# Kernel optimization log

Measured on AMD Instinct MI355X. Metric: run time of the kernel, lower is better.

Reference implementation:

```python
"""Hybrid autoregressive decoder trunk with DEPTH layers.

Each layer has two residual sub-layers.

1. Mixing sub-layer. Pre-RMSNorm, then ONE combined input projection whose columns are split into:
   - q/k/v for sliding-window GQA (ALiBi, QK-norm, per-head sinks);
   - u/v for a chunked causal spatial-gating MLP (gMLP);
   - the input of an S5 complex-diagonal SSM followed by a GLU;
   - three per-channel branch-gate logits.
   The three branches run in parallel on the same normalised input. Each branch output is projected to D_MODEL,
   the projections are merged by sigmoid gates, and the merge passes through one output projection before
   being added to the residual stream.
2. Channel-mixing sub-layer. Pre-RMSNorm, then a gated MLP with a causal width-3 depthwise convolution over
   positions between the up-projection and the activation, added to the residual stream.

Input  x: (BATCH, SEQ, D_MODEL) float32.
Output:   (BATCH, SEQ, D_MODEL).
"""
import math
import jax, jax.numpy as jnp
from jax import lax

D_MODEL = 2048
BATCH = 2
SEQ = 8192
DEPTH = 2

N_Q_HEADS = 8
N_KV_HEADS = 2
HEAD_DIM = 128
Q_PER_KV = N_Q_HEADS // N_KV_HEADS
WINDOW = 128
ATTN_BLOCK = 128
ATTN_W = N_Q_HEADS * HEAD_DIM
KV_W = N_KV_HEADS * HEAD_DIM

SG_GROUPS = 4
SG_CHUNK = 128
SG_GROUP_CH = 128
SG_W = SG_GROUPS * SG_GROUP_CH

SSM_GROUP_CH = 16
SSM_GROUPS = 32
SSM_W = SSM_GROUPS * SSM_GROUP_CH
SSM_STATE = 64
DT_MIN = 0.001
DT_MAX = 0.1

N_BRANCH = 3
GATE_W = N_BRANCH * D_MODEL
SPLIT_POINTS = (
    ATTN_W,
    ATTN_W + KV_W,
    ATTN_W + 2 * KV_W,
    ATTN_W + 2 * KV_W + SG_W,
    ATTN_W + 2 * KV_W + 2 * SG_W,
    ATTN_W + 2 * KV_W + 2 * SG_W + SSM_W,
)
IN_W = SPLIT_POINTS[-1] + GATE_W

D_FF = 5632
CONV_W = 3
EPS = 1e-6


def rms_norm(x, g):
    xf = x.astype(jnp.float32)
    y = xf * lax.rsqrt(jnp.mean(xf * xf, axis=-1, keepdims=True) + EPS)
    return (y * g.astype(jnp.float32)).astype(x.dtype)


def layer_norm(x, g, b):
    xf = x.astype(jnp.float32)
    xc = xf - jnp.mean(xf, axis=-1, keepdims=True)
    var = jnp.mean(xc * xc, axis=-1, keepdims=True)
    y = xc * lax.rsqrt(var + EPS) * g.astype(jnp.float32) + b.astype(jnp.float32)
    return y.astype(x.dtype)


def alibi_slopes():
    return 2.0 ** (-8.0 * jnp.arange(1, N_Q_HEADS + 1, dtype=jnp.float32) / N_Q_HEADS)


def _with_prev_block(t):
    prev = jnp.pad(t, ((0, 0), (1, 0), (0, 0), (0, 0), (0, 0)))[:, :-1]
    return jnp.concatenate([prev, t], axis=2)


def sliding_window_attention(q, k, v, q_gain, k_gain, sinks):
    B, L = q.shape[0], q.shape[1]
    nb = L // ATTN_BLOCK
    q = rms_norm(q.reshape(B, nb, ATTN_BLOCK, N_KV_HEADS, Q_PER_KV, HEAD_DIM), q_gain)
    k = rms_norm(k.reshape(B, nb, ATTN_BLOCK, N_KV_HEADS, HEAD_DIM), k_gain)
    v = v.reshape(B, nb, ATTN_BLOCK, N_KV_HEADS, HEAD_DIM)
    kw = _with_prev_block(k)
    vw = _with_prev_block(v)
    s = jnp.einsum("bnqhgd,bnkhd->bhgnqk", q, kw,
                   preferred_element_type=jnp.float32) * (HEAD_DIM ** -0.5)
    q_idx = jnp.arange(ATTN_BLOCK) + ATTN_BLOCK
    k_idx = jnp.arange(2 * ATTN_BLOCK)
    dist = q_idx[:, None] - k_idx[None, :]
    k_abs = jnp.arange(nb)[:, None] * ATTN_BLOCK + k_idx[None, :] - ATTN_BLOCK
    valid = ((dist >= 0) & (dist < WINDOW))[None] & (k_abs >= 0)[:, None, :]
    slopes = alibi_slopes().reshape(N_KV_HEADS, Q_PER_KV, 1, 1, 1)
    s = s - slopes * dist.astype(jnp.float32)
    s = jnp.where(valid, s, -jnp.inf)
    sink = sinks.astype(jnp.float32).reshape(N_KV_HEADS, Q_PER_KV, 1, 1, 1)
    m = jnp.maximum(jnp.max(s, axis=-1, keepdims=True), sink)
    p = jnp.exp(s - m)
    probs = p / (jnp.sum(p, axis=-1, keepdims=True) + jnp.exp(sink - m))
    o = jnp.einsum("bhgnqk,bnkhd->bnqhgd", probs.astype(vw.dtype), vw)
    return o.reshape(B, L, ATTN_W)


def spatial_gating(z_u, z_v, ln_g, ln_b, w_s, b_s):
    B, L = z_u.shape[0], z_u.shape[1]
    nc = L // SG_CHUNK
    zv = layer_norm(z_v.reshape(B, nc, SG_CHUNK, SG_GROUPS, SG_GROUP_CH), ln_g, ln_b)
    w = w_s * jnp.tril(jnp.ones((SG_CHUNK, SG_CHUNK), dtype=w_s.dtype))
    mixed = jnp.einsum("gts,bnsgc->bntgc", w, zv) + b_s.T[:, :, None]
    return z_u * mixed.reshape(B, L, SG_W)


def s5_glu(u, a_re, a_im, log_dt, b_re, b_im, c_re, c_im, d_skip, w_glu, b_glu):
    B, L = u.shape[0], u.shape[1]
    f32 = jnp.float32
    uf = u.astype(f32).reshape(B, L, SSM_GROUPS, SSM_GROUP_CH)
    lam = lax.complex(a_re.astype(f32), a_im.astype(f32))
    dt = jnp.exp(log_dt.astype(f32))[:, None]
    a_bar = jnp.exp(lam * dt)
    b_mat = lax.complex(b_re.astype(f32), b_im.astype(f32))
    b_bar = ((a_bar - 1.0) / lam)[..., None] * b_mat
    bu = jnp.einsum("gpc,blgc->blgp", b_bar, uf.astype(jnp.complex64))
    a_seq = jnp.broadcast_to(a_bar, bu.shape)

    def combine(left, right):
        a1, x1 = left
        a2, x2 = right
        return a1 * a2, a2 * x1 + x2

    _, h = lax.associative_scan(combine, (a_seq, bu), axis=1)
    c_mat = lax.complex(c_re.astype(f32), c_im.astype(f32))
    y = jnp.real(jnp.einsum("gcp,blgp->blgc", c_mat, h))
    y = y + d_skip.astype(f32).reshape(SSM_GROUPS, SSM_GROUP_CH) * uf
    y = jax.nn.gelu(y.reshape(B, L, SSM_W))
    out = y * jax.nn.sigmoid(y @ w_glu.astype(f32) + b_glu.astype(f32))
    return out.astype(u.dtype)


def conv_ffn(h, w_up, conv_w, conv_b, w_down):
    L = h.shape[1]
    up = h @ w_up
    up_pad = jnp.pad(up, ((0, 0), (CONV_W - 1, 0), (0, 0)))
    conv = conv_b + conv_w[0] * up
    for lag in range(1, CONV_W):
        conv = conv + conv_w[lag] * up_pad[:, CONV_W - 1 - lag:CONV_W - 1 - lag + L]
    gate, val = jnp.split(conv, 2, axis=-1)
    return (jax.nn.gelu(gate) * val) @ w_down


def setup_inputs(seed: int = 0) -> dict:
    key = jax.random.key(seed)
    ks = jax.random.split(key, 32)
    f32 = jnp.float32

    def nrm(k, shape, scale):
        return scale * jax.random.normal(k, shape, f32)

    def gain(k, shape):
        return 1.0 + 0.02 * jax.random.normal(k, shape, f32)

    P = SSM_STATE
    n_idx = jnp.arange(P, dtype=f32)
    return {
        "x": nrm(ks[0], (BATCH, SEQ, D_MODEL), 1.0),
        "norm1_g": gain(ks[1], (DEPTH, D_MODEL)),
        "w_in": nrm(ks[2], (DEPTH, D_MODEL, IN_W), D_MODEL ** -0.5),
        "b_gate": nrm(ks[3], (DEPTH, GATE_W), 0.02),
        "q_norm_g": gain(ks[4], (DEPTH, HEAD_DIM)),
        "k_norm_g": gain(ks[5], (DEPTH, HEAD_DIM)),
        "attn_sinks": nrm(ks[6], (DEPTH, N_Q_HEADS), 0.5),
        "sg_ln_g": gain(ks[7], (DEPTH, SG_GROUPS, SG_GROUP_CH)),
        "sg_ln_b": nrm(ks[8], (DEPTH, SG_GROUPS, SG_GROUP_CH), 0.02),
        "sg_w": nrm(ks[9], (DEPTH, SG_GROUPS, SG_CHUNK, SG_CHUNK), 0.5 * SG_CHUNK ** -0.5),
        "sg_b": 1.0 + nrm(ks[10], (DEPTH, SG_GROUPS, SG_CHUNK), 0.02),
        "ssm_a_re": -0.5 + nrm(ks[11], (DEPTH, SSM_GROUPS, P), 0.01),
        "ssm_a_im": jnp.pi * n_idx + nrm(ks[12], (DEPTH, SSM_GROUPS, P), 0.01),
        "ssm_log_dt": jax.random.uniform(ks[13], (DEPTH, SSM_GROUPS), f32,
                                         math.log(DT_MIN), math.log(DT_MAX)),
        "ssm_b_re": nrm(ks[14], (DEPTH, SSM_GROUPS, P, SSM_GROUP_CH), (2 * SSM_GROUP_CH) ** -0.5),
        "ssm_b_im": nrm(ks[15], (DEPTH, SSM_GROUPS, P, SSM_GROUP_CH), (2 * SSM_GROUP_CH) ** -0.5),
        "ssm_c_re": nrm(ks[16], (DEPTH, SSM_GROUPS, SSM_GROUP_CH, P), (2 * P) ** -0.5),
        "ssm_c_im": nrm(ks[17], (DEPTH, SSM_GROUPS, SSM_GROUP_CH, P), (2 * P) ** -0.5),
        "ssm_d": nrm(ks[18], (DEPTH, SSM_W), 0.5),
        "ssm_w_glu": nrm(ks[19], (DEPTH, SSM_W, SSM_W), SSM_W ** -0.5),
        "ssm_b_glu": nrm(ks[20], (DEPTH, SSM_W), 0.02),
        "w_proj_attn": nrm(ks[21], (DEPTH, ATTN_W, D_MODEL), ATTN_W ** -0.5),
        "w_proj_sg": nrm(ks[22], (DEPTH, SG_W, D_MODEL), SG_W ** -0.5),
        "w_proj_ssm": nrm(ks[23], (DEPTH, SSM_W, D_MODEL), SSM_W ** -0.5),
        "w_out": nrm(ks[24], (DEPTH, D_MODEL, D_MODEL), D_MODEL ** -0.5),
        "norm2_g": gain(ks[25], (DEPTH, D_MODEL)),
        "ffn_w_up": nrm(ks[26], (DEPTH, D_MODEL, 2 * D_FF), D_MODEL ** -0.5),
        "ffn_conv_w": nrm(ks[27], (DEPTH, CONV_W, 2 * D_FF), CONV_W ** -0.5),
        "ffn_conv_b": nrm(ks[28], (DEPTH, 2 * D_FF), 0.02),
        "ffn_w_down": nrm(ks[29], (DEPTH, D_FF, D_MODEL), D_FF ** -0.5),
    }


def reference(x, norm1_g, w_in, b_gate, q_norm_g, k_norm_g, attn_sinks, sg_ln_g, sg_ln_b,
              sg_w, sg_b, ssm_a_re, ssm_a_im, ssm_log_dt, ssm_b_re, ssm_b_im, ssm_c_re,
              ssm_c_im, ssm_d, ssm_w_glu, ssm_b_glu, w_proj_attn, w_proj_sg, w_proj_ssm,
              w_out, norm2_g, ffn_w_up, ffn_conv_w, ffn_conv_b, ffn_w_down):
    B, L = x.shape[0], x.shape[1]
    for l in range(DEPTH):
        h = rms_norm(x, norm1_g[l])
        proj = h @ w_in[l]
        q, k, v, sg_u, sg_v, s_in, gates = jnp.split(proj, SPLIT_POINTS, axis=-1)
        y_attn = sliding_window_attention(q, k, v, q_norm_g[l], k_norm_g[l], attn_sinks[l])
        y_sg = spatial_gating(jax.nn.gelu(sg_u), jax.nn.gelu(sg_v),
                              sg_ln_g[l], sg_ln_b[l], sg_w[l], sg_b[l])
        y_ssm = s5_glu(s_in, ssm_a_re[l], ssm_a_im[l], ssm_log_dt[l], ssm_b_re[l], ssm_b_im[l],
                       ssm_c_re[l], ssm_c_im[l], ssm_d[l], ssm_w_glu[l], ssm_b_glu[l])
        g = jax.nn.sigmoid(gates + b_gate[l]).reshape(B, L, N_BRANCH, D_MODEL)
        merged = (g[:, :, 0] * (y_attn @ w_proj_attn[l])
                  + g[:, :, 1] * (y_sg @ w_proj_sg[l])
                  + g[:, :, 2] * (y_ssm @ w_proj_ssm[l]))
        x = x + merged @ w_out[l]
        x = x + conv_ffn(rms_norm(x, norm2_g[l]), ffn_w_up[l], ffn_conv_w[l],
                         ffn_conv_b[l], ffn_w_down[l])
    return x
```

## Files before the change

### kernel.hip

```cpp
#include <hip/hip_runtime.h>
#include <hip/hip_cooperative_groups.h>
#include <cstdio>
#include <cstdint>
#include <cmath>
namespace cg = cooperative_groups;
#ifndef REP_CONVERT
#define REP_CONVERT 1
#endif
#ifndef REP_SSM
#define REP_SSM 1
#endif
#ifndef REP_ATT
#define REP_ATT 1
#endif
#ifndef MK_MULTI
#define MK_MULTI 0
#endif
namespace pg8 {
#define PG8_LAS __attribute__((address_space(3)))
typedef unsigned short bf16_t;
typedef short bf16x8 __attribute__((ext_vector_type(8)));
typedef float f32x4 __attribute__((ext_vector_type(4)));
typedef unsigned u32x4 __attribute__((ext_vector_type(4)));
constexpr int BM = 256, BK = 64, HALF = 128, HTB = HALF * BK * 2  , STAGE_BYTES = 8 * HTB, NXCD = 8, WGM = 8;
// ... 466 lines not shown
    }
    __syncthreads();
}

__device__ __forceinline__ void sg_unit(LAS unsigned char* lds, const bf16_t* PROJ, bf16_t* YCAT, const float* lng, const float* lnb, const float* sgw, const float* sgb, int unit, int tid, int wave, int lane) {
    const int g = unit & 3, ch = (unit >> 2) & 63, b = unit >> 8;
    const int t0 = b * SEQ + ch * 128;
    LAS bf16_t* Zt = (LAS bf16_t*)lds; LAS float* st = (LAS float*)(lds + 34816);
    const bf16_t* zv = PROJ + (size_t)t0 * INW + 2048 + g * 128;
    {
        const int c16 = tid & 15;
#pragma unroll
        for (int pass = 0; pass < 4; ++pass) {
            const int r = (tid >> 4) + 32 * pass;
            f32x4 v0, v1; pg8::unpack8(*(const u32x4*)(zv + (size_t)r * INW + 8 * c16), v0, v1);
            float sm = (v0[0] + v0[1]) + (v0[2] + v0[3]) + (v1[0] + v1[1]) + (v1[2] + v1[3]);
            sm += __shfl_xor(sm, 1); sm += __shfl_xor(sm, 2); sm += __shfl_xor(sm, 4); sm += __shfl_xor(sm, 8);
            const float mean = sm * (1.f / 128.f);
            v0 = v0 - mean; v1 = v1 - mean;
            float q = (v0[0] * v0[0] + v0[1] * v0[1]) + (v0[2] * v0[2] + v0[3] * v0[3]) + (v1[0] * v1[0] + v1[1] * v1[1]) + (v1[2] * v1[2] + v1[3] * v1[3]);
            q += __shfl_xor(q, 1); q += __shfl_xor(q, 2); q += __shfl_xor(q, 4); q += __shfl_xor(q, 8);
            if (c16 == 0) { st[2 * r] = mean; st[2 * r + 1] = rsqrtf(q * (1.f / 128.f) + EPS); }
        }
    }
    __syncthreads();
#pragma unroll 1
    for (int rg = 0; rg < 2; ++rg) {
        const int r = 64 * rg + lane; const float mean = st[2 * r], rstd = st[2 * r + 1];
#pragma unroll
        for (int cc = 0; cc < 2; ++cc) {
            const int c16 = 2 * wave + cc;
            f32x4 v0, v1; pg8::unpack8(*(const u32x4*)(zv + (size_t)r * INW + 8 * c16), v0, v1);
            const f32x4 a0 = *(const f32x4*)(lng + g * 128 + 8 * c16), a1 = *(const f32x4*)(lng + g * 128 + 8 * c16 + 4);
            const f32x4 b0 = *(const f32x4*)(lnb + g * 128 + 8 * c16), b1 = *(const f32x4*)(lnb + g * 128 + 8 * c16 + 4);
            v0 = (v0 - mean) * rstd * a0 + b0; v1 = (v1 - mean) * rstd * a1 + b1;
            LAS bf16_t* d = Zt + (8 * c16) * 136 + r;
            d[0 * 136] = (bf16_t)f2bf(v0[0]); d[1 * 136] = (bf16_t)f2bf(v0[1]); d[2 * 136] = (bf16_t)f2bf(v0[2]); d[3 * 136] = (bf16_t)f2bf(v0[3]);
            d[4 * 136] = (bf16_t)f2bf(v1[0]); d[5 * 136] = (bf16_t)f2bf(v1[1]); d[6 * 136] = (bf16_t)f2bf(v1[2]); d[7 * 136] = (bf16_t)f2bf(v1[3]);
        }
    }
    __syncthreads();
    const int fr = lane & 15, fq = lane >> 4, t = 16 * wave + fr, nks = (wave >> 1) + 1;
    bf16x8 wf[4];
#pragma unroll
    for (int ks = 0; ks < 4; ++ks) {
        u32x4 w = {0u, 0u, 0u, 0u};
        if (ks < nks) {
            const float* wp = sgw + ((size_t)(g * 128 + t)) * 128 + 32 * ks + 8 * fq;
            f32x4 a0 = *(const f32x4*)wp, a1 = *(const f32x4*)(wp + 4);
            const int s0 = 32 * ks + 8 * fq;
#pragma unroll
            for (int i = 0; i < 4; ++i) { if (s0 + i > t) a0[i] = 0.f; if (s0 + 4 + i > t) a1[i] = 0.f; }
            w = pg8::pack8(a0, a1);
        }
        wf[ks] = as_bf8(w);
    }
    const float bs = sgb[g * 128 + t];
    const bf16_t* zu = PROJ + (size_t)(t0 + t) * INW + 1536 + g * 128 + 4 * fq;
    bf16_t* op = YCAT + (size_t)(t0 + t) * D + 1024 + g * 128 + 4 * fq;
#pragma unroll
    for (int cb = 0; cb < 8; ++cb) {
        f32x4 acc = (f32x4){0.f, 0.f, 0.f, 0.f};
#pragma unroll
        for (int ks = 0; ks < 4; ++ks) if (ks < nks) {
            const bf16x8 zf = *(const LAS bf16x8*)(Zt + (16 * cb + fr) * 136 + 32 * ks + 8 * fq);
            acc = __builtin_amdgcn_mfma_f32_16x16x32_bf16(zf, wf[ks], acc, 0, 0, 0);
        }
        const u32x2 zw = *(const u32x2*)(zu + 16 * cb);
        u32x2 w; w.x = cvt_pk_bf16(bf_lo(zw.x) * (acc[0] + bs), bf_hi(zw.x) * (acc[1] + bs)); w.y = cvt_pk_bf16(bf_lo(zw.y) * (acc[2] + bs), bf_hi(zw.y) * (acc[3] + bs));
        *(u32x2*)(op + 16 * cb) = w;
    }
    __syncthreads();
}

template <bool P3> __device__ __forceinline__ void ssm_unit(CArgs* ap, const float* COEF, int l, const bf16_t* PROJ, float* SST, bf16_t* YS, LAS unsigned char* wlds, int unit, int lane) {
    const int c = unit & 63, g = (unit >> 6) & 31, b = unit >> 11;
    const int fr = lane & 15, fq = lane >> 4;
    float pr[4][4], pi[4][4]; bf16x8 bfr[8];
#pragma unroll
    for (int cb = 0; cb < 4; ++cb) {
        const int gp = (l * 32 + g) * 64 + 16 * cb + fr;
        const f32x4 cf = *(const f32x4*)(COEF + (size_t)(g * 64 + 16 * cb + fr) * 4);
        const float abr = cf[0], abi = cf[1];
        pr[cb][0] = abr; pi[cb][0] = abi;
#pragma unroll
        for (int i = 1; i < 4; ++i) { pr[cb][i] = pr[cb][i - 1] * abr - pi[cb][i - 1] * abi; pi[cb][i] = pr[cb][i - 1] * abi + pi[cb][i - 1] * abr; }
        const float cr = cf[2], ci = cf[3];
        u32x4 wre = {0u, 0u, 0u, 0u}, wim = {0u, 0u, 0u, 0u};
        if (fq < 2) {
            const float* br = ap->in[14] + (size_t)gp * 16 + 8 * fq; const float* bi = ap->in[15] + (size_t)gp * 16 + 8 * fq;
            const f32x4 r0 = *(const f32x4*)br, r1 = *(const f32x4*)(br + 4), i0 = *(const f32x4*)bi, i1 = *(const f32x4*)(bi + 4);
            wre = pg8::pack8(cr * r0 - ci * i0, cr * r1 - ci * i1); wim = pg8::pack8(cr * i0 + ci * r0, cr * i1 + ci * r1);
        }
        bfr[cb] = as_bf8(wre); bfr[cb + 4] = as_bf8(wim);
    }
    bf16x8 cmf[4]; float dsk = 0.f;
    if (P3) {
#pragma unroll
        for (int ks = 0; ks < 4; ++ks) {
            const int k0 = 32 * ks + 8 * fq;
            const float* src = (ks < 2 ? ap->in[16] : ap->in[17]) + ((size_t)(l * 32 + g) * 16 + fr) * 64 + (ks < 2 ? k0 : k0 - 64);
            f32x4 c0 = *(const f32x4*)src, c1 = *(const f32x4*)(src + 4);
            if (ks >= 2) { c0 = -c0; c1 = -c1; }
            cmf[ks] = as_bf8(pg8::pack8(c0, c1));
        }
        dsk = ap->in[18][l * 512 + g * 16 + fr];
    }
    float hr[4], hi[4];
#pragma unroll
    for (int cb = 0; cb < 4; ++cb) { hr[cb] = 0.f; hi[cb] = 0.f; }
    if (P3) {
        float tr[4], ti[4];
#pragma unroll
        for (int cb = 0; cb < 4; ++cb) { tr[cb] = pr[cb][3]; ti[cb] = pi[cb][3];
#pragma unroll
            for (int k = 0; k < 5; ++k) { const float nr = tr[cb] * tr[cb] - ti[cb] * ti[cb], ni = 2.f * tr[cb] * ti[cb]; tr[cb] = nr; ti[cb] = ni; } }
        const float* sp = SST + ((size_t)(unit - c) * 64 + fr) * 2;
        for (int cc = 0; cc < c; ++cc) {
#pragma unroll
            for (int cb = 0; cb < 4; ++cb) { const float2 s = *(const float2*)(sp + (size_t)cc * 128 + 32 * cb);
                const float nr = tr[cb] * hr[cb] - ti[cb] * hi[cb] + s.x, ni = tr[cb] * hi[cb] + ti[cb] * hr[cb] + s.y; hr[cb] = nr; hi[cb] = ni; }
        }
    }
    const size_t row0 = (size_t)(b * SEQ + c * 128);
    LAS bf16_t* Hs = (LAS bf16_t*)wlds;
    u32x4 uwn = {0u, 0u, 0u, 0u};
    if (fq < 2) uwn = *(const u32x4*)(PROJ + (row0 + fr) * INW + 2560 + g * 16 + 8 * fq);
#pragma unroll 1
    for (int blk = 0; blk < 8; ++blk) {
        const u32x4 uw = uwn;
        if (fq < 2) uwn = *(const u32x4*)(PROJ + (row0 + 16 * (blk < 7 ? blk + 1 : blk) + fr) * INW + 2560 + g * 16 + 8 * fq);
        const bf16x8 uf = as_bf8(uw);
        f32x4 bu[8];
#pragma unroll
        for (int k = 0; k < 8; ++k) bu[k] = __builtin_amdgcn_mfma_f32_16x16x32_bf16(uf, bfr[k], (f32x4){0.f, 0.f, 0.f, 0.f}, 0, 0, 0);
#pragma unroll
        for (int cb = 0; cb < 4; ++cb) {
            const float ar = pr[cb][0], ai = pi[cb][0], a4r = pr[cb][3], a4i = pi[cb][3];
            float lr_[4], li_[4];
            lr_[0] = bu[cb][0]; li_[0] = bu[cb + 4][0];
#pragma unroll
            for (int i = 1; i < 4; ++i) { lr_[i] = ar * lr_[i - 1] - ai * li_[i - 1] + bu[cb][i]; li_[i] = ar * li_[i - 1] + ai * lr_[i - 1] + bu[cb + 4][i]; }
            float cr = hr[cb], ci = hi[cb];
#pragma unroll
            for (int j = 0; j < 3; ++j) {
                const float er = __shfl(lr_[3], fr + 16 * j), ei = __shfl(li_[3], fr + 16 * j);
                const float nr = a4r * cr - a4i * ci + er, ni = a4r * ci + a4i * cr + ei;
                if (j < fq) { cr = nr; ci = ni; }
            }
            float h_r[4], h_i[4];
#pragma unroll
            for (int i = 0; i < 4; ++i) { h_r[i] = lr_[i] + pr[cb][i] * cr - pi[cb][i] * ci; h_i[i] = li_[i] + pr[cb][i] * ci + pi[cb][i] * cr; }
            hr[cb] = __shfl(h_r[3], fr + 48); hi[cb] = __shfl(h_i[3], fr + 48);
            if (P3) {
#pragma unroll
                for (int i = 0; i < 4; ++i) { Hs[(4 * fq + i) * 136 + 16 * cb + fr] = (bf16_t)f2bf(h_r[i]); Hs[(4 * fq + i) * 136 + 64 + 16 * cb + fr] = (bf16_t)f2bf(h_i[i]); }
            }
        }
        if (P3) {
            f32x4 y = (f32x4){0.f, 0.f, 0.f, 0.f};
            asm volatile("s_waitcnt lgkmcnt(0)" ::: "memory");
            bf16x8 hf[4];
#pragma unroll
            for (int ks = 0; ks < 4; ++ks) hf[ks] = *(const LAS bf16x8*)(Hs + fr * 136 + 32 * ks + 8 * fq);
            asm volatile("s_waitcnt lgkmcnt(0)" ::: "memory");
#pragma unroll
            for (int ks = 0; ks < 4; ++ks) y = __builtin_amdgcn_mfma_f32_16x16x32_bf16(hf[ks], cmf[ks], y, 0, 0, 0);
#pragma unroll
            for (int i = 0; i < 4; ++i) {
                const size_t row = row0 + 16 * blk + 4 * fq + i;
                const float uu = __uint_as_float(((unsigned)PROJ[row * INW + 2560 + g * 16 + fr]) << 16);
                YS[row * 512 + g * 16 + fr] = (bf16_t)f2bf(gelu_t(y[i] + dsk * uu));
            }
        }
    }
    if (!P3) { if (fq == 0) {
#pragma unroll
        for (int cb = 0; cb < 4; ++cb) *(float2*)(SST + ((size_t)unit * 64 + 16 * cb + fr) * 2) = make_float2(hr[cb], hi[cb]); } }
}

__device__ __forceinline__ void ssm_coef_phase(CArgs* ap, int l, float* COEF, int gw, int lane) {
    if (gw < 32) {
        const int g = gw, p = lane;
        const float dt = expf(ap->in[13][l * 32 + g]);
        const float lr = ap->in[11][(l * 32 + g) * 64 + p], li = ap->in[12][(l * 32 + g) * 64 + p];
        const float x = lr * dt, y = li * dt;
        const float ex = expf(x), cs = cosf(y), sn = sinf(y), sh = sinf(0.5f * y);
        const float abr = ex * cs, abi = ex * sn;
        const float nr = expm1f(x) * cs - 2.f * sh * sh, ni = abi;
        const float den = 1.f / (lr * lr + li * li);
        *(f32x4*)(COEF + (size_t)(g * 64 + p) * 4) = (f32x4){abr, abi, (nr * lr + ni * li) * den, (ni * lr - nr * li) * den};
    }
}
__device__ __forceinline__ void ssm_setup(CArgs* ap, const float* COEF, int l, int g, int p, float& abr, float& abi, float (&bbr)[16], float (&bbi)[16]) {
    const f32x4 cf = *(const f32x4*)(COEF + (size_t)(g * 64 + p) * 4);
    abr = cf[0]; abi = cf[1];
    const float cr = cf[2], ci = cf[3];
    const float* br = ap->in[14] + ((size_t)(l * 32 + g) * 64 + p) * 16; const float* bi = ap->in[15] + ((size_t)(l * 32 + g) * 64 + p) * 16;
#pragma unroll
    for (int q = 0; q < 4; ++q) { const f32x4 r4 = *(const f32x4*)(br + 4 * q), i4 = *(const f32x4*)(bi + 4 * q);
#pragma unroll
        for (int i = 0; i < 4; ++i) { bbr[4 * q + i] = cr * r4[i] - ci * i4[i]; bbi[4 * q + i] = cr * i4[i] + ci * r4[i]; } }
}
__device__ __forceinline__ void load_u16(const bf16_t* p, float (&u)[16]) {
    const u32x4 w0 = ((const u32x4*)p)[0], w1 = ((const u32x4*)p)[1];
    u[0] = bf_lo(w0.x); u[1] = bf_hi(w0.x); u[2] = bf_lo(w0.y); u[3] = bf_hi(w0.y); u[4] = bf_lo(w0.z); u[5] = bf_hi(w0.z); u[6] = bf_lo(w0.w); u[7] = bf_hi(w0.w);
    u[8] = bf_lo(w1.x); u[9] = bf_hi(w1.x); u[10] = bf_lo(w1.y); u[11] = bf_hi(w1.y); u[12] = bf_lo(w1.z); u[13] = bf_hi(w1.z); u[14] = bf_lo(w1.w); u[15] = bf_hi(w1.w);
}
__device__ __forceinline__ void ssm_pass1(CArgs* ap, const float* COEF, int l, const bf16_t* PROJ, float* SST, int unit, int lane) {
    const int c = unit & 63, g = (unit >> 6) & 31, b = unit >> 11;
    float abr, abi, bbr[16], bbi[16];
    ssm_setup(ap, COEF, l, g, lane, abr, abi, bbr, bbi);
    const bf16_t* up = PROJ + (size_t)(b * SEQ + c * 128) * INW + 2560 + g * 16;
    float hr = 0.f, hi = 0.f;
#pragma unroll 4
    for (int t = 0; t < 128; ++t) {
        float u[16]; load_u16(up + (size_t)t * INW, u);
        float br = 0.f, bi = 0.f;
#pragma unroll
        for (int k = 0; k < 16; ++k) { br += bbr[k] * u[k]; bi += bbi[k] * u[k]; }
        const float nr = abr * hr - abi * hi + br, ni = abr * hi + abi * hr + bi; hr = nr; hi = ni;
    }
    *(float2*)(SST + ((size_t)unit * 64 + lane) * 2) = make_float2(hr, hi);
}
template <int HALFN> __device__ __forceinline__ void rs_stage(float (&v)[64], int lane) {
    if constexpr (HALFN == 32 || HALFN == 16) {
#pragma unroll
        for (int i = 0; i < HALFN; ++i) {
            float a = v[i], b = v[i + HALFN];
            if constexpr (HALFN == 32) asm volatile("s_nop 1\n\tv_permlane32_swap_b32 %0, %1" : "+v"(a), "+v"(b));
            else asm volatile("s_nop 1\n\tv_permlane16_swap_b32 %0, %1" : "+v"(a), "+v"(b));
            v[i] = a + b;
        }
    } else {
        const bool bit = (lane & HALFN) != 0;
#pragma unroll
        for (int i = 0; i < HALFN; ++i) { const float keep = bit ? v[i + HALFN] : v[i], send = bit ? v[i] : v[i + HALFN]; v[i] = keep + __shfl_xor(send, HALFN); }
    }
}
__device__ __forceinline__ void ssm_pass3(CArgs* ap, const float* COEF, int l, const bf16_t* PROJ, const float* SST, bf16_t* YS, int unit, int lane) {
    const int c = unit & 63, g = (unit >> 6) & 31, b = unit >> 11;
    float abr, abi, bbr[16], bbi[16];
    ssm_setup(ap, COEF, l, g, lane, abr, abi, bbr, bbi);
    typedef float f32x2v __attribute__((ext_vector_type(2)));
    f32x2v cre2[8], cim2[8], bb2[16];
#pragma unroll
    for (int k = 0; k < 8; ++k) { cre2[k] = (f32x2v){ap->in[16][((size_t)(l * 32 + g) * 16 + 2 * k) * 64 + lane], ap->in[16][((size_t)(l * 32 + g) * 16 + 2 * k + 1) * 64 + lane]};
        cim2[k] = (f32x2v){ap->in[17][((size_t)(l * 32 + g) * 16 + 2 * k) * 64 + lane], ap->in[17][((size_t)(l * 32 + g) * 16 + 2 * k + 1) * 64 + lane]}; }
#pragma unroll
    for (int k = 0; k < 16; ++k) bb2[k] = (f32x2v){bbr[k], bbi[k]};
    const float dsk = ap->in[18][l * 512 + g * 16 + (lane & 15)];
    float tr = abr, ti = abi;
#pragma unroll
    for (int k = 0; k < 7; ++k) { const float nr = tr * tr - ti * ti, ni = 2.f * tr * ti; tr = nr; ti = ni; }
    float hr = 0.f, hi = 0.f;
    const float* sp = SST + ((size_t)(unit - c) * 64 + lane) * 2;
    int cc = 0;
    for (; cc + 8 <= c; cc += 8) {
        float2 s8[8];
#pragma unroll
        for (int j = 0; j < 8; ++j) s8[j] = *(const float2*)(sp + (size_t)(cc + j) * 128);
#pragma unroll
        for (int j = 0; j < 8; ++j) { const float nr = tr * hr - ti * hi + s8[j].x, ni = tr * hi + ti * hr + s8[j].y; hr = nr; hi = ni; }
    }
    for (; cc < c; ++cc) { const float2 s = *(const float2*)(sp + (size_t)cc * 128); const float nr = tr * hr - ti * hi + s.x, ni = tr * hi + ti * hr + s.y; hr = nr; hi = ni; }
    const size_t row0 = (size_t)(b * SEQ + c * 128);
    const bf16_t* up = PROJ + row0 * INW + 2560 + g * 16;
    u32x4 wn[8];
#pragma unroll
    for (int tt = 0; tt < 4; ++tt) { wn[2 * tt] = ((const u32x4*)(up + (size_t)tt * INW))[0]; wn[2 * tt + 1] = ((const u32x4*)(up + (size_t)tt * INW))[1]; }
    const int ott = lane >> 4, ok = lane & 15;
    unsigned short uun = up[(size_t)ott * INW + ok];
#pragma unroll 1
    for (int t = 0; t < 128; t += 4) {
        float v[64];
        u32x4 wc[8];
#pragma unroll
        for (int j = 0; j < 8; ++j) wc[j] = wn[j];
        const unsigned short uuc = uun;
        const int tn = (t + 4 < 128) ? t + 4 : t;
#pragma unroll
        for (int tt = 0; tt < 4; ++tt) { wn[2 * tt] = ((const u32x4*)(up + (size_t)(tn + tt) * INW))[0]; wn[2 * tt + 1] = ((const u32x4*)(up + (size_t)(tn + tt) * INW))[1]; }
        uun = up[(size_t)(tn + ott) * INW + ok];
#pragma unroll
        for (int tt = 0; tt < 4; ++tt) {
            const u32x4 w0 = wc[2 * tt], w1 = wc[2 * tt + 1];
            float u[16];
            u[0] = bf_lo(w0.x); u[1] = bf_hi(w0.x); u[2] = bf_lo(w0.y); u[3] = bf_hi(w0.y); u[4] = bf_lo(w0.z); u[5] = bf_hi(w0.z); u[6] = bf_lo(w0.w); u[7] = bf_hi(w0.w);
            u[8] = bf_lo(w1.x); u[9] = bf_hi(w1.x); u[10] = bf_lo(w1.y); u[11] = bf_hi(w1.y); u[12] = bf_lo(w1.z); u[13] = bf_hi(w1.z); u[14] = bf_lo(w1.w); u[15] = bf_hi(w1.w);
            f32x2v b2 = (f32x2v){0.f, 0.f};
#pragma unroll
            for (int k = 0; k < 16; ++k) b2 += bb2[k] * u[k];
            const float nr = abr * hr - abi * hi + b2.x, ni = abr * hi + abi * hr + b2.y; hr = nr; hi = ni;
#pragma unroll
            for (int k = 0; k < 8; ++k) { const f32x2v p = cre2[k] * hr - cim2[k] * hi; v[tt * 16 + 2 * k] = p.x; v[tt * 16 + 2 * k + 1] = p.y; }
        }
        rs_stage<32>(v, lane); rs_stage<16>(v, lane); rs_stage<8>(v, lane); rs_stage<4>(v, lane); rs_stage<2>(v, lane); rs_stage<1>(v, lane);
        const float uu = __uint_as_float(((unsigned)uuc) << 16);
        const float y = gelu_t(v[0] + dsk * uu);
        YS[(row0 + t + ott) * 512 + g * 16 + ok] = (bf16_t)f2bf(y);
    }
}

__device__ __forceinline__ void fixup_phase(const float* RAW, bf16_t* ACT, const float* cw, const float* cb, int gtid, int nthr) {
    constexpr int NC4 = DFF / 4;
    for (int it = gtid; it < 256 * 2 * NC4; it += nthr) {
        const int c = (it % NC4) * 4, r = (it / NC4) & 1, sl = it / (2 * NC4);
        const int tc = (c >> 7) * 256 + (c & 127);
        const float* base = RAW + (size_t)sl * 4 * NUP + tc; const float* prev = base - (size_t)4 * NUP;
        const bool first = (sl & 127) == 0;
        const f32x4 z = (f32x4){0.f, 0.f, 0.f, 0.f};
        const f32x4 g0 = *(const f32x4*)(base + (size_t)r * NUP), v0 = *(const f32x4*)(base + (size_t)r * NUP + 128);
        const f32x4 g63 = first ? z : *(const f32x4*)(prev + (size_t)3 * NUP), v63 = first ? z : *(const f32x4*)(prev + (size_t)3 * NUP + 128);
        f32x4 g1, g2, v1, v2;
        if (r == 1) { g1 = *(const f32x4*)base; v1 = *(const f32x4*)(base + 128); g2 = g63; v2 = v63; }
        else { g1 = g63; v1 = v63; g2 = first ? z : *(const f32x4*)(prev + (size_t)2 * NUP); v2 = first ? z : *(const f32x4*)(prev + (size_t)2 * NUP + 128); }
        const f32x4 cgt = *(const f32x4*)(cb + c) + *(const f32x4*)(cw + c) * g0 + *(const f32x4*)(cw + NUP + c) * g1 + *(const f32x4*)(cw + 2 * NUP + c) * g2;
        const f32x4 cvl = *(const f32x4*)(cb + DFF + c) + *(const f32x4*)(cw + DFF + c) * v0 + *(const f32x4*)(cw + NUP + DFF + c) * v1 + *(const f32x4*)(cw + 2 * NUP + DFF + c) * v2;
        const f32x4 o = pg8::gelu4(cgt) * cvl;
        u32x2 w; w.x = cvt_pk_bf16(o[0], o[1]); w.y = cvt_pk_bf16(o[2], o[3]);
        *(u32x2*)(ACT + (size_t)(64 * sl + r) * DFF + c) = w;
    }
}

#define XB_TMO      128
#define XB_XCNT(j)  (256  + 64 * (j))
#define XB_XSUB(j)  (1280 + 64 * (j))
#define XB_XGEN(j)  (2304 + 64 * (j))
#define XB_TOP      3328
#define XB_TOPGEN   3392
#define XCD_BAR_WORDS 3456
#define XB_SPIN_CAP (1u << 18)

__device__ __forceinline__ unsigned xb_ld(unsigned* p)              { return __hip_atomic_load(p, __ATOMIC_RELAXED, __HIP_MEMORY_SCOPE_AGENT); }
__device__ __forceinline__ unsigned xb_add(unsigned* p, unsigned v) { return __hip_atomic_fetch_add(p, v, __ATOMIC_RELAXED, __HIP_MEMORY_SCOPE_AGENT); }
__device__ __forceinline__ unsigned xb_xcc_id() { return (unsigned)__builtin_amdgcn_s_getreg((3 << 11) | 20) & 0xFu; }
#define XB_SPIN(cond, bar) do { unsigned _sp = 0; while (cond) { __builtin_amdgcn_s_sleep(1); \
    if ((++_sp & 255u) == 0u) { if (xb_ld(&(bar)[XB_TMO])) break; if (_sp > XB_SPIN_CAP) { atomicAdd(&(bar)[XB_TMO], 1u); break; } } } } while (0)

struct XcdBarrier {
    unsigned* bar; unsigned x;
    volatile LAS unsigned* st;
};

__device__ __forceinline__ XcdBarrier xcd_barrier_post(unsigned* bar, volatile LAS unsigned* st) {
    XcdBarrier b; b.bar = bar; b.x = xb_xcc_id(); b.st = st;
    if (threadIdx.x == 0) (void)xb_add(&bar[XB_XCNT(b.x)], 1u);
    return b;
}
__device__ __forceinline__ void xcd_barrier_complete(unsigned* bar, unsigned x, unsigned& nloc, unsigned& nx) {
    const unsigned G = gridDim.x * gridDim.y * gridDim.z;
    unsigned sum, cnt, mine, sp = 0u;
    for (;;) {
        sum = 0u; cnt = 0u; mine = 0u;
#pragma unroll
        for (unsigned j = 0; j < 16; ++j) { const unsigned c = xb_ld(&bar[XB_XCNT(j)]); sum += c; cnt += (c > 0u) ? 1u : 0u; mine = (j == x) ? c : mine; }
        if (sum == G) break;
        __builtin_amdgcn_s_sleep(1);
        if ((++sp & 255u) == 0u) { if (xb_ld(&bar[XB_TMO])) break; if (sp > XB_SPIN_CAP) { atomicAdd(&bar[XB_TMO], 1u); break; } }
    }
    nloc = mine > 0u ? mine : 1u; nx = cnt > 0u ? cnt : 1u;
}

__device__ __forceinline__ void xcd_barrier(const XcdBarrier& b) {
    asm volatile("s_waitcnt vmcnt(0)" ::: "memory");
    __syncthreads();
    if (threadIdx.x == 0) {
        unsigned* bar = b.bar;
        __builtin_amdgcn_s_waitcnt(0);
        unsigned nloc = b.st[0], nx = b.st[1];
        if (nloc == 0u) { xcd_barrier_complete(bar, b.x, nloc, nx); b.st[0] = nloc; b.st[1] = nx; }
        const unsigned old = xb_add(&bar[XB_XSUB(b.x)], 1u);
        const unsigned gen = old / nloc;
        if (old + 1u == (gen + 1u) * nloc) {
            __builtin_amdgcn_fence(__ATOMIC_RELEASE, "agent");
            asm volatile("s_waitcnt vmcnt(0)" ::: "memory");
            const unsigned og = xb_add(&bar[XB_TOP], 1u);
            const unsigned tg = og / nx;
            if (og + 1u == (tg + 1u) * nx) xb_add(&bar[XB_TOPGEN], 1u);
            else XB_SPIN(xb_ld(&bar[XB_TOPGEN]) == tg, bar);
            __builtin_amdgcn_fence(__ATOMIC_ACQUIRE, "agent");
            xb_add(&bar[XB_XGEN(b.x)], 1u);
            asm volatile("s_waitcnt vmcnt(0)" ::: "memory");
        } else {
            XB_SPIN(xb_ld(&bar[XB_XGEN(b.x)]) == gen, bar);
            __builtin_amdgcn_fence(__ATOMIC_ACQUIRE, "agent");
            asm volatile("s_waitcnt vmcnt(0)" ::: "memory");
        }
    }
    __syncthreads();
}

#ifdef ONLY_MODE
#define ONLY_MODE_OK(m) ((m) == ONLY_MODE)
#else
#define ONLY_MODE_OK(m) true
#endif
#ifndef PG8_SP2
#define PG8_SP2 true
#endif
#ifndef PG8_ALIGN
#define PG8_ALIGN true
#endif
template <int MODE> __device__ __forceinline__ void run_gemm(LAS unsigned char* lds, const bf16_t* A, int lda, const bf16_t* Bt, int Mr, int N, int K, const pg8::Epi<MODE>& E, int wave_in) {
    pg8::Gemm g{A, Bt, Mr, N, K, lda}; pg8::StaticOrder S; S.init(Mr, N, (int)gridDim.x, (int)blockIdx.x);
#if !defined(NO_GEMM) && (!defined(ONLY_MODE) || 1)
    if (ONLY_MODE_OK(MODE)) pg8::gemm_phase<pg8::Epi<MODE>, pg8::StaticOrder, PG8_ALIGN, PG8_SP2>(lds, g, S, E, wave_in);
#endif
}

__global__ void __launch_bounds__(NTHR, 2) fwd(Args a) {
    extern __shared__ __attribute__((aligned(16))) unsigned char lds_raw[];
    LAS unsigned char* lds = (LAS unsigned char*)lds_raw;
    cg::grid_group grid = cg::this_grid();
    const int ph_lo = a.ph_lo, ph_hi = a.ph_hi;
    const int wave_s = __builtin_amdgcn_readfirstlane((int)threadIdx.x >> 6);
    constexpr int MISC_OFF = 139264;
    if (threadIdx.x < 16) ((LAS unsigned*)(lds + MISC_OFF))[threadIdx.x] = 0u;
    __syncthreads();
    (void)xcd_barrier_post((unsigned*)(a.ws + WS_BAR), (volatile LAS unsigned*)(lds + MISC_OFF) + 8);
    for (int ph = ph_lo; ph < ph_hi; ++ph) {
        CArgs* ap = (CArgs*)__builtin_amdgcn_kernarg_segment_ptr();
        asm volatile("" : "+s"(ap));
        int tid_ = wave_s * 64 + (int)__builtin_amdgcn_mbcnt_hi(~0u, __builtin_amdgcn_mbcnt_lo(~0u, 0u)); asm volatile("" : "+v"(tid_));
        const int tid = tid_, lane = tid & 63, wave = wave_s;
        const int G = gridDim.x, gw = blockIdx.x * NWAVES + wave, NGW = G * NWAVES;
        unsigned char* ws = ap->ws;
        bf16_t* XB = (bf16_t*)(ws + WS_XB); bf16_t* MRG = (bf16_t*)(ws + WS_MRG);
        bf16_t* PROJ = (bf16_t*)(ws + WS_PROJ); bf16_t* YCAT = (bf16_t*)(ws + WS_YCAT); bf16_t* YS = (bf16_t*)(ws + WS_YS); float* SST = (float*)(ws + WS_SST);
        bf16_t* ACT = (bf16_t*)(ws + WS_ACT); float* RAW = (float*)(ws + WS_RAW);
        {
            const int l = ph / PPL, sp = ph % PPL;
            const unsigned char* wl = ws + WS_W;
            float* SS = (float*)(ws + WS_SS);
            float* COEF = (float*)(ws + WS_COEF);
            if (sp == 0) { ssm_coef_phase(ap, l, COEF, gw, lane); convert_phase(ap, l, lds, gw, NGW, wave, lane); if (l == 0) xb_phase(ap->in[0], XB, SS, gw, NGW, lane); }
            else if (sp == 1) { pg8::Epi<pg8::EP_INPROJ> E{PROJ, INW, ap->in[3] + l * 6144, nullptr, 0, nullptr, nullptr, SS + (size_t)(2 * l) * M, nullptr, nullptr}; run_gemm<pg8::EP_INPROJ>(lds, XB, D, (const bf16_t*)(wl + O_WIN), M, INW, D, E, wave); }
            else if (sp == 2) {
                for (int u = blockIdx.x; u < 256; u += G) attn_unit(lds, PROJ, YCAT, ap->in[4] + l * 128, ap->in[5] + l * 128, ap->in[6] + l * 8, u, tid, wave, lane);
                for (int u = blockIdx.x; u < 512; u += G) sg_unit(lds, PROJ, YCAT, ap->in[7] + l * 512, ap->in[8] + l * 512, ap->in[9] + (size_t)l * 4 * 128 * 128, ap->in[10] + l * 512, u, tid, wave, lane);
                for (int u = gw; u < 4096; u += NGW) ssm_unit<false>(ap, COEF, l, PROJ, SST, YS, lds + wave * 4352, u, lane);
            }
            else if (sp == 3) { for (int u = gw; u < 4096; u += NGW) ssm_pass3(ap, COEF, l, PROJ, SST, YS, u, lane); }
            else if (sp == 4) { pg8::Epi<pg8::EP_GLU> E{YCAT + 1536, D, ap->in[20] + l * 512, YS, 512, nullptr}; run_gemm<pg8::EP_GLU>(lds, YS, 512, (const bf16_t*)(wl + O_WGLU), M, 512, 512, E, wave); }
            else if (sp == 5) {
                { pg8::Epi<pg8::EP_MERGE0> E{MRG, D, nullptr, PROJ + 3072, INW, nullptr}; run_gemm<pg8::EP_MERGE0>(lds, YCAT, D, (const bf16_t*)(wl + O_WA), M, D, 1024, E, wave); }
#pragma unroll 1
                for (int j = 1; j < 3; ++j) { pg8::Epi<pg8::EP_MERGE1> E{MRG, D, nullptr, PROJ + 3072 + j * D, INW, nullptr};
                    run_gemm<pg8::EP_MERGE1>(lds, YCAT + 512 + 512 * j, D, (const bf16_t*)(wl + (j == 1 ? O_WSG : O_WSSM)), M, D, 512, E, wave); }
            }
            else if (sp == 7) { pg8::Epi<pg8::EP_UPCONV> E{ACT, DFF, ap->in[27] + (size_t)l * 3 * NUP, nullptr, 0, ap->in[28] + (size_t)l * NUP, RAW, SS + (size_t)(2 * l + 1) * M, nullptr, nullptr};
                run_gemm<pg8::EP_UPCONV>(lds, XB, D, (const bf16_t*)(wl + O_WUP), M, NUP, D, E, wave); }
            else if (sp == 8) fixup_phase(RAW, ACT, ap->in[27] + (size_t)l * 3 * NUP, ap->in[28] + (size_t)l * NUP, blockIdx.x * NTHR + tid, G * NTHR);
            else {
                const bf16_t* A; const bf16_t* Bt; int K; float* sso;
                if (sp == 6) { A = MRG; Bt = (const bf16_t*)(wl + O_WOUT); K = D; sso = SS + (size_t)(2 * l + 1) * M; }
                else { A = ACT; Bt = (const bf16_t*)(wl + O_WDN); K = DFF; sso = (l == 0) ? SS + (size_t)2 * M : nullptr; }
                pg8::Epi<pg8::EP_RESID> E{sso ? nullptr : ap->out, D, nullptr, nullptr, 0, nullptr, nullptr, nullptr, XB, sso};
                run_gemm<pg8::EP_RESID>(lds, A, K, Bt, M, D, K, E, wave);
            }
        }
        if (ph + 1 < ph_hi) {
            if (ph == ph_lo) grid.sync();
            else { XcdBarrier bar; bar.bar = (unsigned*)(ws + WS_BAR); bar.x = xb_xcc_id(); bar.st = (volatile LAS unsigned*)(lds + MISC_OFF) + 8; xcd_barrier(bar); }
        }
    }
}
}

extern "C" void kernel_launch(void* const* d_in, const int* in_sizes, int n_in, void* d_out, int out_size, void* d_ws, size_t ws_size, hipStream_t stream) {
    using namespace mk;
    static int grid = 0;
    if (grid == 0) {
        if (n_in != 30 || out_size != M * D || ws_size < WS_END) { fprintf(stderr, "kernel_launch: unexpected problem (n_in %d out %d ws %zu need %zu)\n", n_in, out_size, ws_size, (size_t)WS_END); grid = -1; return; }
        int dev = 0, cus = 0, per_cu = 0;
        (void)hipGetDevice(&dev); (void)hipDeviceGetAttribute(&cus, hipDeviceAttributeMultiprocessorCount, dev);
        (void)hipFuncSetAttribute((const void*)fwd, hipFuncAttributeMaxDynamicSharedMemorySize, LDS_BYTES);
        if (hipOccupancyMaxActiveBlocksPerMultiprocessor(&per_cu, (const void*)fwd, NTHR, LDS_BYTES) != hipSuccess || per_cu < 1) { fprintf(stderr, "kernel_launch: occupancy query gave %d\n", per_cu); per_cu = 1; }
        (void)hipGetLastError();
        grid = cus * 1;
    }
    if (grid < 0) return;
    Args a{};
    for (int i = 0; i < 30; ++i) a.in[i] = (const float*)d_in[i];
    a.out = (float*)d_out; a.ws = (unsigned char*)d_ws;
    (void)hipMemsetAsync((unsigned char*)d_ws + WS_SS, 0, (size_t)1 * MiB, stream);
#if MK_MULTI
    for (int p = 0; p < NPH; ++p) { a.ph_lo = p; a.ph_hi = p + 1; hipLaunchKernelGGL(fwd, dim3(grid), dim3(NTHR), LDS_BYTES, stream, a); }
#else
    a.ph_lo = 0; a.ph_hi = NPH;
    void* args[] = {&a};
    hipError_t e = hipLaunchCooperativeKernel((const void*)fwd, dim3(grid), dim3(NTHR), args, LDS_BYTES, stream);
    if (e != hipSuccess) fprintf(stderr, "cooperative launch failed: %s (grid %d)\n", hipGetErrorString(e), grid);
#endif
}
```

Before: 4.484 ms.

## Compute SSM pass-3 output projection with fp32 MFMA via staged LDS states

Replaces the SSM third pass with a variant that runs the complex state recurrence per lane, stages 16 timesteps of hidden states into per-wave LDS, then computes the C-projection readout with 16x16x4 fp32 MFMA instead of a per-timestep cross-lane reduction (rs_stage shuffles). The aim is to remove the shuffle-heavy reduction cost. The variant adds LDS usage per wave (8448 bytes at that offset) and relies only on lgkmcnt waits for intra-wave LDS ordering, which could limit occupancy or be fragile.

```diff
diff --git a/kernel.hip b/kernel.hip
--- a/kernel.hip
+++ b/kernel.hip
@@ -792,6 +792,89 @@
     }
 }
 
+__device__ __forceinline__ void ssm_pass3h(CArgs* ap, const float* COEF, int l, const bf16_t* PROJ, const float* SST, bf16_t* YS, LAS unsigned char* wlds, int unit, int lane) {
+    const int c = unit & 63, g = (unit >> 6) & 31, b = unit >> 11;
+    const int fr = lane & 15, fq = lane >> 4;
+    float abr, abi, bbr[16], bbi[16];
+    ssm_setup(ap, COEF, l, g, lane, abr, abi, bbr, bbi);
+    typedef float f32x2v __attribute__((ext_vector_type(2)));
+    f32x2v bb2[16];
+#pragma unroll
+    for (int k = 0; k < 16; ++k) bb2[k] = (f32x2v){bbr[k], bbi[k]};
+    float cmB[32];
+#pragma unroll
+    for (int j = 0; j < 8; ++j) {
+        const int k0 = 16 * j + 4 * fq;
+        const float* src = (j < 4 ? ap->in[16] : ap->in[17]) + ((size_t)(l * 32 + g) * 16 + fr) * 64 + (j < 4 ? k0 : k0 - 64);
+        const f32x4 c4 = *(const f32x4*)src;
+#pragma unroll
+        for (int r = 0; r < 4; ++r) cmB[4 * j + r] = (j < 4) ? c4[r] : -c4[r];
+    }
+    const float dsk = ap->in[18][l * 512 + g * 16 + fr];
+    float tr = abr, ti = abi;
+#pragma unroll
+    for (int k = 0; k < 7; ++k) { const float nr = tr * tr - ti * ti, ni = 2.f * tr * ti; tr = nr; ti = ni; }
+    float hr = 0.f, hi = 0.f;
+    const float* sp = SST + ((size_t)(unit - c) * 64 + lane) * 2;
+    int cc = 0;
+    for (; cc + 8 <= c; cc += 8) {
+        float2 s8[8];
+#pragma unroll
+        for (int j = 0; j < 8; ++j) s8[j] = *(const float2*)(sp + (size_t)(cc + j) * 128);
+#pragma unroll
+        for (int j = 0; j < 8; ++j) { const float nr = tr * hr - ti * hi + s8[j].x, ni = tr * hi + ti * hr + s8[j].y; hr = nr; hi = ni; }
+    }
+    for (; cc < c; ++cc) { const float2 s = *(const float2*)(sp + (size_t)cc * 128); const float nr = tr * hr - ti * hi + s.x, ni = tr * hi + ti * hr + s.y; hr = nr; hi = ni; }
+    const size_t row0 = (size_t)(b * SEQ + c * 128);
+    const bf16_t* up = PROJ + row0 * INW + 2560 + g * 16;
+    LAS float* Hf = (LAS float*)wlds;
+    u32x4 wn[8];
+#pragma unroll
+    for (int tt = 0; tt < 4; ++tt) { wn[2 * tt] = ((const u32x4*)(up + (size_t)tt * INW))[0]; wn[2 * tt + 1] = ((const u32x4*)(up + (size_t)tt * INW))[1]; }
+#pragma unroll 1
+    for (int blk = 0; blk < 8; ++blk) {
+        unsigned short uq[4];
+#pragma unroll
+        for (int i = 0; i < 4; ++i) uq[i] = up[(size_t)(16 * blk + 4 * fq + i) * INW + fr];
+#pragma unroll 1
+        for (int q = 0; q < 4; ++q) {
+            const int t = 16 * blk + 4 * q;
+            u32x4 wc[8];
+#pragma unroll
+            for (int j = 0; j < 8; ++j) wc[j] = wn[j];
+            const int tn = (t + 4 < 128) ? t + 4 : t;
+#pragma unroll
+            for (int tt = 0; tt < 4; ++tt) { wn[2 * tt] = ((const u32x4*)(up + (size_t)(tn + tt) * INW))[0]; wn[2 * tt + 1] = ((const u32x4*)(up + (size_t)(tn + tt) * INW))[1]; }
+#pragma unroll
+            for (int tt = 0; tt < 4; ++tt) {
+                const u32x4 w0 = wc[2 * tt], w1 = wc[2 * tt + 1];
+                float u[16];
+                u[0] = bf_lo(w0.x); u[1] = bf_hi(w0.x); u[2] = bf_lo(w0.y); u[3] = bf_hi(w0.y); u[4] = bf_lo(w0.z); u[5] = bf_hi(w0.z); u[6] = bf_lo(w0.w); u[7] = bf_hi(w0.w);
+                u[8] = bf_lo(w1.x); u[9] = bf_hi(w1.x); u[10] = bf_lo(w1.y); u[11] = bf_hi(w1.y); u[12] = bf_lo(w1.z); u[13] = bf_hi(w1.z); u[14] = bf_lo(w1.w); u[15] = bf_hi(w1.w);
+                f32x2v b2 = (f32x2v){0.f, 0.f};
+#pragma unroll
+                for (int k = 0; k < 16; ++k) b2 += bb2[k] * u[k];
+                const float nr = abr * hr - abi * hi + b2.x, ni = abr * hi + abi * hr + b2.y; hr = nr; hi = ni;
+                Hf[(4 * q + tt) * 132 + lane] = hr; Hf[(4 * q + tt) * 132 + 64 + lane] = hi;
+            }
+        }
+        asm volatile("s_waitcnt lgkmcnt(0)" ::: "memory");
+        f32x4 y = (f32x4){0.f, 0.f, 0.f, 0.f};
+#pragma unroll
+        for (int j = 0; j < 8; ++j) {
+            const f32x4 a4 = *(const LAS f32x4*)(Hf + fr * 132 + 16 * j + 4 * fq);
+#pragma unroll
+            for (int r = 0; r < 4; ++r) y = __builtin_amdgcn_mfma_f32_16x16x4f32(a4[r], cmB[4 * j + r], y, 0, 0, 0);
+        }
+        asm volatile("s_waitcnt lgkmcnt(0)" ::: "memory");
+#pragma unroll
+        for (int i = 0; i < 4; ++i) {
+            const size_t row = row0 + 16 * blk + 4 * fq + i;
+            YS[row * 512 + g * 16 + fr] = (bf16_t)f2bf(gelu_t(y[i] + dsk * __uint_as_float(((unsigned)uq[i]) << 16)));
+        }
+    }
+}
+
 __device__ __forceinline__ void fixup_phase(const float* RAW, bf16_t* ACT, const float* cw, const float* cb, int gtid, int nthr) {
     constexpr int NC4 = DFF / 4;
     for (int it = gtid; it < 256 * 2 * NC4; it += nthr) {
@@ -931,7 +1014,7 @@
                 for (int u = blockIdx.x; u < 512; u += G) sg_unit(lds, PROJ, YCAT, ap->in[7] + l * 512, ap->in[8] + l * 512, ap->in[9] + (size_t)l * 4 * 128 * 128, ap->in[10] + l * 512, u, tid, wave, lane);
                 for (int u = gw; u < 4096; u += NGW) ssm_unit<false>(ap, COEF, l, PROJ, SST, YS, lds + wave * 4352, u, lane);
             }
-            else if (sp == 3) { for (int u = gw; u < 4096; u += NGW) ssm_pass3(ap, COEF, l, PROJ, SST, YS, u, lane); }
+            else if (sp == 3) { for (int u = gw; u < 4096; u += NGW) ssm_pass3h(ap, COEF, l, PROJ, SST, YS, lds + wave * 8448, u, lane); }
             else if (sp == 4) { pg8::Epi<pg8::EP_GLU> E{YCAT + 1536, D, ap->in[20] + l * 512, YS, 512, nullptr}; run_gemm<pg8::EP_GLU>(lds, YS, 512, (const bf16_t*)(wl + O_WGLU), M, 512, 512, E, wave); }
             else if (sp == 5) {
                 { pg8::Epi<pg8::EP_MERGE0> E{MRG, D, nullptr, PROJ + 3072, INW, nullptr}; run_gemm<pg8::EP_MERGE0>(lds, YCAT, D, (const bf16_t*)(wl + O_WA), M, D, 1024, E, wave); }
```

After: 4.364 ms. 2.7% less time.
